# Kernel optimization log

Hardware: AMD Instinct MI355X
Metric: run time of the kernel (lower is better)

Reference implementation:

```python
"""Hybrid bidirectional encoder block (Hymba-style parallel head groups).

Each layer:
  n = RMSNorm(h)
  one combined input projection n @ w_in, columns partitioned into
    group A: 2-D neighbourhood attention (NATTEN style) q/k/v, 8 heads x 64
    group B: bidirectional gated linear attention (GLA, chunked) q/k (4 x 64),
             v and output gate r (4 x 128), two rank-16 decay-gate factors
             (one per scan direction)
  h = h + concat(A(n), B(n)) @ w_out
  h = h + squared-ReLU MLP(RMSNorm(h))
final RMSNorm.

Inputs: x (BATCH, SEQ, D_MODEL) float32 plus per-layer parameters stacked on a
leading DEPTH axis. Output: (BATCH, SEQ, D_MODEL).
Tokens form a grid: row = t // GRID_W, col = t % GRID_W.
"""
import jax, jax.numpy as jnp
from jax import lax
import numpy as np

D_MODEL = 1024
BATCH = 2
SEQ = 8192
DEPTH = 1

GRID_W = 64
NA_HEAD_DIM = 64
NA_WIDTH = D_MODEL // 2
NA_HEADS = NA_WIDTH // NA_HEAD_DIM
NA_KH = 8
NA_KW = 16
GLA_HEADS = 4
GLA_VAL_WIDTH = D_MODEL - NA_WIDTH
GLA_DV = GLA_VAL_WIDTH // GLA_HEADS
GLA_DK = GLA_DV // 2
GLA_KEY_WIDTH = GLA_HEADS * GLA_DK
GLA_GATE_RANK = 16
GLA_GATE_NORM = 16.0
GLA_CHUNK = 64
D_MIX = NA_WIDTH + GLA_VAL_WIDTH
D_FF = 4 * D_MODEL
IN_SPLITS = [NA_WIDTH, NA_WIDTH, NA_WIDTH,
             GLA_KEY_WIDTH, GLA_KEY_WIDTH, GLA_VAL_WIDTH, GLA_VAL_WIDTH,
             GLA_GATE_RANK, GLA_GATE_RANK]
D_IN = sum(IN_SPLITS)
EPS = 1e-6


def rmsnorm(x, g):
    xf = x.astype(jnp.float32)
    y = xf * lax.rsqrt(jnp.mean(xf * xf, axis=-1, keepdims=True) + EPS)
    return (y * g.astype(jnp.float32)).astype(x.dtype)


def neighbourhood_attention(q, k, v, rpb):
    """q,k,v: (B, T, H, dh); rpb: (H, 2*NA_KH-1, 2*NA_KW-1). Returns (B, T, H*dh)."""
    B, T, H, dh = q.shape
    R = T // GRID_W
    W = GRID_W
    KH = min(NA_KH, R)
    KW = NA_KW
    grid = lambda t: t.reshape(B, R, W, H, dh).transpose(0, 3, 1, 2, 4)
    qg, kg, vg = grid(q), grid(k), grid(v)
    rows = jnp.arange(R)
    row_start = jnp.clip(rows - KH // 2, 0, R - KH)
    row_idx = row_start[:, None] + jnp.arange(KH)[None, :]
    k_rows = kg[:, :, row_idx]
    v_rows = vg[:, :, row_idx]
    scores = jnp.einsum('bhrqd,bhrikd->bhrqik', qg, k_rows).astype(jnp.float32)
    scores = scores * (dh ** -0.5)
    dr_idx = row_idx - rows[:, None] + (NA_KH - 1)
    cols = jnp.arange(W)
    dc = cols[None, :] - cols[:, None]
    dc_idx = jnp.clip(dc, -(KW - 1), KW - 1) + (KW - 1)
    bias = rpb.astype(jnp.float32)[:, dr_idx[:, None, :, None], dc_idx[None, :, None, :]]
    col_start = jnp.clip(cols - KW // 2, 0, W - KW)
    in_win = (cols[None, :] >= col_start[:, None]) & (cols[None, :] < col_start[:, None] + KW)
    scores = jnp.where(in_win[None, None, None, :, None, :], scores + bias[None], -jnp.inf)
    p = jax.nn.softmax(scores.reshape(B, H, R, W, KH * W), axis=-1).reshape(B, H, R, W, KH, W)
    out = jnp.einsum('bhrqik,bhrikd->bhrqd', p.astype(v.dtype), v_rows)
    return out.transpose(0, 2, 3, 1, 4).reshape(B, T, H * dh)


def gla_chunked(q, k, v, log_a, strict):
    """One-direction chunked GLA. q,k,log_a: (B,H,T,dk); v: (B,H,T,dv).
    o_i = q_i^T S_i with S_i = sum_{j<=i (or j<i if strict)} (prod_{m=j+1..i} a_m) k_j v_j^T."""
    B, H, T, dk = q.shape
    dv = v.shape[-1]
    C = GLA_CHUNK
    N = T // C
    q = q.reshape(B, H, N, C, dk)
    k = k.reshape(B, H, N, C, dk)
    v = v.reshape(B, H, N, C, dv)
    b = jnp.cumsum(log_a.reshape(B, H, N, C, dk), axis=-2)
    q_dec = q * jnp.exp(b)
    k_inv = k * jnp.exp(-b)
    mask = jnp.tril(jnp.ones((C, C), dtype=bool), k=-1 if strict else 0)
    A = jnp.where(mask, jnp.einsum('bhnid,bhnjd->bhnij', q_dec, k_inv), 0.0)
    o_intra = jnp.einsum('bhnij,bhnje->bhnie', A, v)
    b_last = b[..., -1:, :]
    contrib = jnp.einsum('bhncd,bhnce->bhnde', k * jnp.exp(b_last - b), v)
    decay = jnp.exp(b_last[..., 0, :])

    def step(S, inp):
        g, c = inp
        return g[..., None] * S + c, S

    S0 = jnp.zeros((B, H, dk, dv), dtype=contrib.dtype)
    _, S_prev = lax.scan(step, S0, (jnp.moveaxis(decay, 2, 0), jnp.moveaxis(contrib, 2, 0)))
    S_prev = jnp.moveaxis(S_prev, 0, 2)
    o = o_intra + jnp.einsum('bhncd,bhnde->bhnce', q_dec, S_prev)
    return o.reshape(B, H, T, dv)


def bidirectional_gla(q, k, v, r, z_f, z_b, gu_f, gb_f, gu_b, gb_b, norm_g):
    """q,k: (B,T,Hk*dk); v,r: (B,T,H*dv); z_*: (B,T,rank). Returns (B,T,H*dv)."""
    B, T, _ = q.shape
    bhtd = lambda t, d: t.reshape(B, T, GLA_HEADS, d).transpose(0, 2, 1, 3)
    qh = bhtd(q, GLA_DK) * (GLA_DK ** -0.5)
    kh = bhtd(k, GLA_DK)
    vh = bhtd(v, GLA_DV)
    log_a_f = jax.nn.log_sigmoid((z_f @ gu_f + gb_f).astype(jnp.float32)) / GLA_GATE_NORM
    log_a_b = jax.nn.log_sigmoid((z_b @ gu_b + gb_b).astype(jnp.float32)) / GLA_GATE_NORM
    la_f = bhtd(log_a_f, GLA_DK)
    la_b = bhtd(log_a_b, GLA_DK)
    fwd = gla_chunked(qh, kh, vh, la_f, strict=False)
    flip = lambda t: jnp.flip(t, axis=2)
    bwd = flip(gla_chunked(flip(qh), flip(kh), flip(vh), flip(la_b), strict=True))
    o = (fwd + bwd).astype(v.dtype).transpose(0, 2, 1, 3)
    o = rmsnorm(o, norm_g) * jax.nn.silu(r.reshape(B, T, GLA_HEADS, GLA_DV))
    return o.reshape(B, T, GLA_VAL_WIDTH)


def hybrid_mixer(h, ln_g, w_in, rpb, gu_f, gb_f, gu_b, gb_b, norm_g, w_out):
    B, T, _ = h.shape
    n = rmsnorm(h, ln_g)
    proj = n @ w_in
    offsets = [int(o) for o in np.cumsum(IN_SPLITS)[:-1]]
    qa, ka, va, qg, kg, vg, rg, zf, zb = jnp.split(proj, offsets, axis=-1)
    na_heads = lambda t: t.reshape(B, T, NA_HEADS, NA_HEAD_DIM)
    y_na = neighbourhood_attention(na_heads(qa), na_heads(ka), na_heads(va), rpb)
    y_gla = bidirectional_gla(qg, kg, vg, rg, zf, zb, gu_f, gb_f, gu_b, gb_b, norm_g)
    return jnp.concatenate([y_na, y_gla], axis=-1) @ w_out


def sqrelu_mlp(h, ln_g, w1, w2):
    u = rmsnorm(h, ln_g) @ w1
    return jnp.square(jax.nn.relu(u)) @ w2


def setup_inputs(seed: int = 0) -> dict:
    key = jax.random.key(seed)
    ks = jax.random.split(key, 16)
    nrm = lambda k, shape, s: jax.random.normal(k, shape, jnp.float32) * s
    L = DEPTH
    return {
        "x": nrm(ks[0], (BATCH, SEQ, D_MODEL), 1.0),
        "ln_mix_g": 1.0 + nrm(ks[1], (L, D_MODEL), 0.02),
        "w_in": nrm(ks[2], (L, D_MODEL, D_IN), D_MODEL ** -0.5),
        "na_rpb": nrm(ks[3], (L, NA_HEADS, 2 * NA_KH - 1, 2 * NA_KW - 1), 0.02),
        "gla_gate_up_fwd": nrm(ks[4], (L, GLA_GATE_RANK, GLA_KEY_WIDTH), GLA_GATE_RANK ** -0.5),
        "gla_gate_bias_fwd": nrm(ks[5], (L, GLA_KEY_WIDTH), 0.1),
        "gla_gate_up_bwd": nrm(ks[6], (L, GLA_GATE_RANK, GLA_KEY_WIDTH), GLA_GATE_RANK ** -0.5),
        "gla_gate_bias_bwd": nrm(ks[7], (L, GLA_KEY_WIDTH), 0.1),
        "gla_norm_g": 1.0 + nrm(ks[8], (L, GLA_DV), 0.02),
        "w_out": nrm(ks[9], (L, D_MIX, D_MODEL), D_MIX ** -0.5),
        "ln_ff_g": 1.0 + nrm(ks[10], (L, D_MODEL), 0.02),
        "w_ff1": nrm(ks[11], (L, D_MODEL, D_FF), D_MODEL ** -0.5),
        "w_ff2": nrm(ks[12], (L, D_FF, D_MODEL), D_FF ** -0.5),
        "ln_final_g": 1.0 + nrm(ks[13], (D_MODEL,), 0.02),
    }


def reference(x, ln_mix_g, w_in, na_rpb, gla_gate_up_fwd, gla_gate_bias_fwd,
              gla_gate_up_bwd, gla_gate_bias_bwd, gla_norm_g, w_out,
              ln_ff_g, w_ff1, w_ff2, ln_final_g):
    h = x
    for l in range(DEPTH):
        h = h + hybrid_mixer(h, ln_mix_g[l], w_in[l], na_rpb[l],
                             gla_gate_up_fwd[l], gla_gate_bias_fwd[l],
                             gla_gate_up_bwd[l], gla_gate_bias_bwd[l],
                             gla_norm_g[l], w_out[l])
        h = h + sqrelu_mlp(h, ln_ff_g[l], w_ff1[l], w_ff2[l])
    return rmsnorm(h, ln_final_g)
```

## Files before the change

### kernel.hip

```cpp
#include <hip/hip_runtime.h>
#include <hip/hip_cooperative_groups.h>
#include <cstdio>
#include <cstdint>
#include <cmath>
namespace cg = cooperative_groups;
namespace pg8 {
#define PG8_LAS __attribute__((address_space(3)))
typedef unsigned short bf16_t;
typedef short bf16x8 __attribute__((ext_vector_type(8)));
typedef float f32x4 __attribute__((ext_vector_type(4)));
typedef unsigned u32x4 __attribute__((ext_vector_type(4)));
constexpr int BM = 256, BK = 64, HALF = 128, HTB = HALF * BK * 2  , STAGE_BYTES = 8 * HTB, NXCD = 8, WGM = 8;

__host__ __device__ __forceinline__ int lds_byte(int r, int c) { const int st = (r >> 4) * 2 + (c >> 5), rr = r & 15, cc = c & 31, ob = rr * 64 + cc * 2; return st * 1024 + (ob ^ (((ob >> 9) & 1) << 5)); }
__host__ __device__ __forceinline__ void stage_rc(int b, int& R, int& C) { const int st = b / 1024, sb = b % 1024, swz = sb ^ (((sb >> 9) & 1) << 5); R = (st >> 1) * 16 + swz / 64; C = (st & 1) * 32 + (swz % 64) / 2; }
__host__ __device__ __forceinline__ int perm32(int rho) { const int n = rho >> 4, i = rho & 15; return 8 * (i >> 2) + 4 * n + (i & 3); }

struct Unit { int pm, pn; };
struct Gemm { const bf16_t* A; const bf16_t* Bt; int M, N, K; };

struct StaticOrder {
    int nM, nN, nwg, G, c;
    __host__ __device__ void init(int M, int N, int G_, int c_) { nM = M / BM; nN = N / BM; nwg = nM * nN; G = G_; c = c_; }
    __host__ __device__ bool next(int i, Unit& u) const {
// ... 179 lines not shown
    const unsigned ldsw = (unsigned)wid * 1024u;
    const int aoff = lds_byte(wr * 64 + fr, fq * 8), boff = lds_byte(wc * 32 + fr, fq * 8);
#define PG8_SA(b, h) (((b) * 2 + (h)) * HTB)
#define PG8_SB(b, h) ((4 + (b) * 2 + (h)) * HTB)
#define PG8_STAGE(bufoff, gbase, voff) do { _Pragma("unroll") for (int _i = 0; _i < 2; ++_i) \
        __builtin_amdgcn_global_load_lds((const unsigned*)((const char*)(gbase) + (voff)[_i]), (PG8_LAS unsigned*)(lds + (bufoff) + ldsw + _i * 8192), 16, 0, 0); } while (0)
#define PG8_LDA(dst, b, h) do { _Pragma("unroll") for (int m = 0; m < 4; ++m) _Pragma("unroll") for (int k = 0; k < 2; ++k) dst[m][k] = *(const PG8_LAS bf16x8*)(lds + PG8_SA(b, h) + aoff + m * 2048 + k * 1024); } while (0)
#define PG8_LDB(dst, b, h) do { _Pragma("unroll") for (int n = 0; n < 2; ++n) _Pragma("unroll") for (int k = 0; k < 2; ++k) dst[n][k] = *(const PG8_LAS bf16x8*)(lds + PG8_SB(b, h) + boff + n * 2048 + k * 1024); } while (0)
#define PG8_MMA(ai, bj, At, Bt) do { __builtin_amdgcn_s_setprio(1); _Pragma("unroll") for (int m = 0; m < 4; ++m) _Pragma("unroll") for (int n = 0; n < 2; ++n) _Pragma("unroll") for (int k = 0; k < 2; ++k) \
        acc[ai][bj][m][n] = __builtin_amdgcn_mfma_f32_16x16x32_bf16(Bt[n][k], At[m][k], acc[ai][bj][m][n], 0, 0, 0); __builtin_amdgcn_s_setprio(0); } while (0)
#define PG8_WAIT_V(n) asm volatile("s_waitcnt vmcnt(" #n ")" ::: "memory")
#define PG8_WAIT_L(n) asm volatile("s_waitcnt lgkmcnt(" #n ")" ::: "memory")
#define PG8_BAR __builtin_amdgcn_s_barrier()
#define PG8_SCHED __builtin_amdgcn_sched_barrier(0)
    Unit cur, nxt; int ui = 0;
    if (!S.next(0, cur)) return;
    f32x4 acc[2][2][4][2];
#pragma unroll
    for (int a = 0; a < 2; ++a)
#pragma unroll
        for (int b = 0; b < 2; ++b)
#pragma unroll
            for (int m = 0; m < 4; ++m)
#pragma unroll
                for (int n = 0; n < 2; ++n) acc[a][b][m][n] = (f32x4){0.f, 0.f, 0.f, 0.f};
    bf16x8 At[4][2], B0[2][2], B1[2][2];
    const char* cA = (const char*)g.A + (size_t)cur.pm * tstep; const char* cB = (const char*)g.Bt + (size_t)cur.pn * tstep;
    S.a_ready(cur);
    if constexpr (SP2) {
        PG8_STAGE(PG8_SB(0, 0), cB, voffB); PG8_STAGE(PG8_SB(0, 1), cB + hstep, voffB); PG8_STAGE(PG8_SA(0, 0), cA, voffA); PG8_STAGE(PG8_SA(0, 1), cA + hstep, voffA);
        if (wr == 1) PG8_BAR;
        PG8_WAIT_V(2); PG8_BAR;
        PG8_STAGE(PG8_SB(1, 0), cB + kstep, voffB); PG8_STAGE(PG8_SA(1, 0), cA + kstep, voffA); PG8_STAGE(PG8_SB(1, 1), cB + hstep + kstep, voffB);
        PG8_WAIT_V(6); PG8_BAR;
    } else {
        PG8_STAGE(PG8_SB(0, 0), cB, voffB); PG8_STAGE(PG8_SA(0, 0), cA, voffA); PG8_STAGE(PG8_SB(0, 1), cB + hstep, voffB); PG8_STAGE(PG8_SA(0, 1), cA + hstep, voffA);
        if (wr == 1) PG8_BAR;
        PG8_WAIT_V(4); PG8_BAR;
        PG8_STAGE(PG8_SB(1, 0), cB + kstep, voffB); PG8_STAGE(PG8_SA(1, 0), cA + kstep, voffA); PG8_STAGE(PG8_SB(1, 1), cB + hstep + kstep, voffB);
        PG8_WAIT_V(6); PG8_BAR;
    }
    for (;;) {
        const bool has_next = S.next(ui + 1, nxt);
        const char* nA = has_next ? (const char*)g.A + (size_t)nxt.pm * tstep : cA; const char* nB = has_next ? (const char*)g.Bt + (size_t)nxt.pn * tstep : cB;
        for (int t = 0; t < nt; t += 2) {
            const bool last = (t == nt - 2);
            const char* a1 = cA + (size_t)(t + 1) * kstep;
            const char* a2 = last ? nA : cA + (size_t)(t + 2) * kstep; const char* b2 = last ? nB : cB + (size_t)(t + 2) * kstep;
            const char* a3 = a2 + kstep; const char* b3 = b2 + kstep;
            if (last && has_next) S.a_ready(nxt);
            if constexpr (SP2) {
            PG8_LDB(B0, 0, 0); PG8_LDB(B1, 0, 1); PG8_SCHED; PG8_LDA(At, 0, 0); PG8_STAGE(PG8_SA(1, 1), a1 + hstep, voffA);
            PG8_WAIT_V(8); PG8_WAIT_L(0); PG8_BAR; PG8_MMA(0, 0, At, B0); PG8_MMA(0, 1, At, B1); PG8_BAR; PG8_SCHED;
            PG8_LDA(At, 0, 1); PG8_STAGE(PG8_SB(0, 0), b2, voffB); PG8_STAGE(PG8_SB(0, 1), b2 + hstep, voffB); PG8_STAGE(PG8_SA(0, 0), a2, voffA);
            PG8_WAIT_V(8); PG8_WAIT_L(0); PG8_BAR; PG8_MMA(1, 0, At, B0); PG8_MMA(1, 1, At, B1); PG8_BAR; PG8_SCHED;
            PG8_LDB(B0, 1, 0); PG8_LDB(B1, 1, 1); PG8_SCHED; PG8_LDA(At, 1, 0); PG8_STAGE(PG8_SA(0, 1), a2 + hstep, voffA);
            PG8_WAIT_V(8); PG8_WAIT_L(0); PG8_BAR; PG8_MMA(0, 0, At, B0); PG8_MMA(0, 1, At, B1); PG8_BAR; PG8_SCHED;
            PG8_LDA(At, 1, 1); PG8_STAGE(PG8_SB(1, 0), b3, voffB); PG8_STAGE(PG8_SB(1, 1), b3 + hstep, voffB); PG8_STAGE(PG8_SA(1, 0), a3, voffA);
            PG8_WAIT_V(8); PG8_WAIT_L(0); PG8_BAR; PG8_MMA(1, 0, At, B0); PG8_MMA(1, 1, At, B1); PG8_BAR; PG8_SCHED;
            } else {
            PG8_LDB(B0, 0, 0); PG8_SCHED; PG8_LDA(At, 0, 0); PG8_STAGE(PG8_SA(1, 1), a1 + hstep, voffA);
            PG8_WAIT_L(8); PG8_BAR; PG8_WAIT_L(0); PG8_MMA(0, 0, At, B0); PG8_BAR; PG8_SCHED;
            PG8_LDB(B1, 0, 1); PG8_STAGE(PG8_SB(0, 0), b2, voffB);
            PG8_BAR; PG8_WAIT_L(0); PG8_MMA(0, 1, At, B1); PG8_BAR;
            PG8_LDA(At, 0, 1); PG8_STAGE(PG8_SA(0, 0), a2, voffA);
            PG8_BAR; PG8_WAIT_L(0); PG8_MMA(1, 0, At, B0); PG8_BAR; PG8_SCHED;
            PG8_STAGE(PG8_SB(0, 1), b2 + hstep, voffB);
            PG8_WAIT_V(6); PG8_BAR; PG8_MMA(1, 1, At, B1); PG8_BAR;
            PG8_LDB(B0, 1, 0); PG8_SCHED; PG8_LDA(At, 1, 0); PG8_STAGE(PG8_SA(0, 1), a2 + hstep, voffA);
            PG8_WAIT_L(8); PG8_BAR; PG8_WAIT_L(0); PG8_MMA(0, 0, At, B0); PG8_BAR; PG8_SCHED;
            PG8_LDB(B1, 1, 1); PG8_STAGE(PG8_SB(1, 0), b3, voffB);
            PG8_BAR; PG8_WAIT_L(0); PG8_MMA(0, 1, At, B1); PG8_BAR;
            PG8_LDA(At, 1, 1); PG8_STAGE(PG8_SA(1, 0), a3, voffA);
            PG8_BAR; PG8_WAIT_L(0); PG8_MMA(1, 0, At, B0); PG8_BAR; PG8_SCHED;
            PG8_STAGE(PG8_SB(1, 1), b3 + hstep, voffB);
            PG8_WAIT_V(6); PG8_BAR; PG8_MMA(1, 1, At, B1); PG8_BAR;
            }
        }
        if constexpr (ALIGN_EPI) { if (wr == 0) PG8_BAR; }
        if constexpr (!Epi::AFTER_DRAIN) { E(acc, cur, wr, wc, fr, fq); S.done(cur); }
        if (!has_next) break;
#pragma unroll
        for (int a = 0; a < 2; ++a)
#pragma unroll
            for (int b = 0; b < 2; ++b)
#pragma unroll
                for (int m = 0; m < 4; ++m)
#pragma unroll
                    for (int n = 0; n < 2; ++n) acc[a][b][m][n] = (f32x4){0.f, 0.f, 0.f, 0.f};
        cur = nxt; cA = nA; cB = nB; ++ui;
        if constexpr (ALIGN_EPI) { if (wr == 1) PG8_BAR; }
    }
    PG8_WAIT_V(0);
    if constexpr (!ALIGN_EPI) { if (wr == 0) PG8_BAR; }
    PG8_BAR;
    if constexpr (Epi::AFTER_DRAIN) { E.fused(acc, cur, wr, wc, fr, fq, lds, wid, lane); S.done(cur); }
#undef PG8_SA
#undef PG8_SB
#undef PG8_STAGE
#undef PG8_LDA
#undef PG8_LDB
#undef PG8_MMA
#undef PG8_WAIT_V
#undef PG8_WAIT_L
#undef PG8_BAR
#undef PG8_SCHED
}
}
#define GAS __attribute__((address_space(1)))
#define LAS __attribute__((address_space(3)))
typedef unsigned short bf16;
typedef unsigned v4u __attribute__((ext_vector_type(4)));
typedef unsigned v2u __attribute__((ext_vector_type(2)));
typedef float f32x4 __attribute__((ext_vector_type(4)));
typedef short bf16x8 __attribute__((ext_vector_type(8)));
typedef short s16x4 __attribute__((ext_vector_type(4)));

constexpr int NWAVES = 8, NTHR = 512;
constexpr int T = 8192, D = 1024, M = 16384, NPROJ = 3072, DIN = 3104, FF = 4096;
constexpr float EPS = 1e-6f;
constexpr int C_QA = 0, C_KA = 512, C_VA = 1024, C_QG = 1536, C_KG = 1792, C_VG = 2048, C_RG = 2560;

constexpr size_t MiB = 1u << 20;
constexpr size_t WS_SS2 = 0, WS_SS3 = 65536, WS_BAR = 131072, WS_PCNT = 131072 + 16384, WS_ZERO_BYTES = 32768, WS_DEC = 262144, WS_Z = 1 * MiB;
constexpr size_t WS_WIN = 4 * MiB, WS_WO = 11 * MiB, WS_W1 = 13 * MiB, WS_W2 = 21 * MiB;
constexpr size_t WS_XN = 32 * MiB, WS_Y = 32 * MiB, WS_PROJ = 64 * MiB, WS_CON = 160 * MiB, WS_SP = 224 * MiB;
constexpr size_t WS_HB = 64 * MiB, WS_ACT = 96 * MiB, WS_END = 256 * MiB;
constexpr int LDS_BYTES = 163840;

__device__ __forceinline__ unsigned f2bf(float f) { unsigned u = __builtin_bit_cast(unsigned, f); return (u + 0x7fffu + ((u >> 16) & 1u)) >> 16; }
__device__ __forceinline__ unsigned pk2(float lo, float hi) { return f2bf(lo) | (f2bf(hi) << 16); }
__device__ __forceinline__ float bf2f(unsigned short h) { return __builtin_bit_cast(float, (unsigned)h << 16); }
__device__ __forceinline__ float wave_sum(float v) {
#pragma unroll
    for (int o = 1; o < 64; o <<= 1) v += __shfl_xor(v, o);
    return v;
}
__device__ __forceinline__ f32x4 mfma16(bf16x8 x, bf16x8 y, f32x4 c) { return __builtin_amdgcn_mfma_f32_16x16x32_bf16(x, y, c, 0, 0, 0); }
typedef short v4i16_t __attribute__((ext_vector_type(4)));
__device__ __forceinline__ s16x4 tr4(const LAS unsigned char* p) { return __builtin_bit_cast(s16x4, __builtin_amdgcn_ds_read_tr16_b64_v4i16((LAS v4i16_t*)p)); }
__device__ __forceinline__ bf16x8 cat8(s16x4 a, s16x4 b) { bf16x8 r; r[0] = a[0]; r[1] = a[1]; r[2] = a[2]; r[3] = a[3]; r[4] = b[0]; r[5] = b[1]; r[6] = b[2]; r[7] = b[3]; return r; }
__device__ __forceinline__ bf16x8 pack8(f32x4 a, f32x4 b) {
    v4u w; w.x = pg8::cvt_pk_bf16(a[0], a[1]); w.y = pg8::cvt_pk_bf16(a[2], a[3]); w.z = pg8::cvt_pk_bf16(b[0], b[1]); w.w = pg8::cvt_pk_bf16(b[2], b[3]);
    return __builtin_bit_cast(bf16x8, w);
}

struct Frame {
    LAS unsigned char* lds;
    int tid, lane, wave, vcu, G;
};

__device__ __forceinline__ void p0_transpose_item(const float* W, int K, int N, bf16* WT, const float* gk, LAS float* scr, int item, int lane) {
    const int nblk = N / 32, kb = item / nblk, nb = item % nblk, k0 = 64 * kb, n0 = 32 * nb;
#pragma unroll 8
    for (int i = 0; i < 32; ++i) { const int kk = 2 * i + (lane >> 5); float v = W[(size_t)(k0 + kk) * N + n0 + (lane & 31)]; if (gk) v *= gk[k0 + kk]; scr[kk * 33 + (lane & 31)] = v; }
    asm volatile("s_waitcnt lgkmcnt(0)" ::: "memory");
    const int c = lane & 7;
#pragma unroll
    for (int j = 0; j < 4; ++j) { const int n = (lane >> 3) + 8 * j; const LAS float* s = scr + (8 * c) * 33 + n;
        v4u o; o.x = pk2(s[0 * 33], s[1 * 33]); o.y = pk2(s[2 * 33], s[3 * 33]); o.z = pk2(s[4 * 33], s[5 * 33]); o.w = pk2(s[6 * 33], s[7 * 33]);
        *(v4u*)(WT + (size_t)(n0 + n) * K + k0 + 8 * c) = o; }
    asm volatile("s_waitcnt lgkmcnt(0)" ::: "memory");
}
__device__ __forceinline__ void phase_prologue(const Frame& F, const float* x, const float* g_mix, const float* w_in, const float* w_out, const float* g_ff, const float* w1, const float* w2, unsigned char* ws) {
    LAS float* scr = (LAS float*)(F.lds + F.wave * 16384);
    const int gw = F.vcu * NWAVES + F.wave, NGW = F.G * NWAVES;
    constexpr int I_IN = (D / 64) * (DIN / 32), I_O = (D / 64) * (D / 32), I_1 = (D / 64) * (FF / 32), I_2 = (FF / 64) * (D / 32);
    constexpr int NITEMS = I_IN + I_O + I_1 + I_2;
    for (int it = gw; it < NITEMS; it += NGW) {
        int r = it;
        if (r < I_IN) { p0_transpose_item(w_in, D, DIN, (bf16*)(ws + WS_WIN), nullptr, scr, r, F.lane); continue; } r -= I_IN;
        if (r < I_O) { p0_transpose_item(w_out, D, D, (bf16*)(ws + WS_WO), nullptr, scr, r, F.lane); continue; } r -= I_O;
        if (r < I_1) { p0_transpose_item(w1, D, FF, (bf16*)(ws + WS_W1), g_ff, scr, r, F.lane); continue; } r -= I_1;
        p0_transpose_item(w2, FF, D, (bf16*)(ws + WS_W2), nullptr, scr, r, F.lane);
    }
    { float* ss = (float*)(ws + WS_SS2); for (int i = (F.vcu * NTHR + F.tid); i < 2 * M; i += F.G * NTHR) ss[i] = 0.f; }
    bf16* XN = (bf16*)(ws + WS_XN);
    f32x4 gv[4];
#pragma unroll
    for (int j = 0; j < 4; ++j) gv[j] = ((const f32x4*)g_mix)[F.lane + 64 * j];
    for (int m = gw; m < M; m += NGW) {
        const f32x4* xr = (const f32x4*)(x + (size_t)m * D) + F.lane;
        f32x4 v[4]; float s = 0.f;
#pragma unroll
        for (int j = 0; j < 4; ++j) { v[j] = xr[64 * j]; s += (v[j].x * v[j].x + v[j].y * v[j].y) + (v[j].z * v[j].z + v[j].w * v[j].w); }
        const float rs = 1.0f / sqrtf(wave_sum(s) * (1.f / D) + EPS);
        unsigned long long* o8 = (unsigned long long*)(XN + (size_t)m * D) + F.lane;
#pragma unroll
        for (int j = 0; j < 4; ++j) { const f32x4 o = v[j] * rs * gv[j]; o8[64 * j] = (unsigned long long)pk2(o.x, o.y) | ((unsigned long long)pk2(o.z, o.w) << 32); }
    }
}

__device__ __forceinline__ void phase_z(const Frame& F, const bf16* XN, const bf16* Wz, float* Z) {
    const int fr = F.lane & 15, fq = F.lane >> 4, mt = F.wave & 3, nt = F.wave >> 2;
    for (int rb = F.vcu; rb < M / 64; rb += F.G) {
        const bf16* ap = XN + (size_t)(rb * 64 + mt * 16 + fr) * D + 8 * fq;
        const bf16* bp = Wz + (size_t)(nt * 16 + fr) * D + 8 * fq;
        f32x4 acc = {0.f, 0.f, 0.f, 0.f};
#pragma unroll 8
        for (int ks = 0; ks < D / 32; ++ks) { const bf16x8 a = *(const bf16x8*)(ap + ks * 32), b = *(const bf16x8*)(bp + ks * 32); acc = mfma16(b, a, acc); }
        *(f32x4*)(Z + (size_t)(rb * 64 + mt * 16 + fr) * 32 + nt * 16 + 4 * fq) = acc;
    }
}

constexpr int NA_STR = 144, NA_VSTR = 136, NA_K_OFF = 0, NA_V_OFF = 512 * NA_STR, NA_RPB_OFF = NA_V_OFF + 512 * NA_VSTR, NA_X_OFF = NA_RPB_OFF + 1872, NA_X_PAIR = 18 * 256;
static_assert(NA_X_OFF + 4 * NA_X_PAIR <= LDS_BYTES - 64, "natten LDS map");
__device__ __forceinline__ void natten_compute(const Frame& F, const bf16x8 (&qf)[2], bf16* Y, int b, int h, int r, int rs) {
    LAS unsigned char* lds = F.lds;
    const size_t tokq0 = (size_t)b * T + r * 64;
    const int fr = F.lane & 15, fq = F.lane >> 4, jq = F.wave & 3, kh = F.wave >> 2;
    const int wc0 = (jq == 0) ? 0 : (jq == 1) ? 8 : (jq == 2) ? 24 : 32;
    f32x4 s[8];
#pragma unroll
    for (int il = 0; il < 4; ++il)
#pragma unroll
        for (int ct = 0; ct < 2; ++ct) {
            const LAS unsigned char* kp = lds + NA_K_OFF + (((rs + 4 * kh + il) & 7) * 64 + wc0 + 16 * ct + fr) * NA_STR + fq * 16;
            const bf16x8 k0 = *(const LAS bf16x8*)kp, k1 = *(const LAS bf16x8*)(kp + 64);
            f32x4 a = {0.f, 0.f, 0.f, 0.f}; a = mfma16(k0, qf[0], a); a = mfma16(k1, qf[1], a); s[il * 2 + ct] = a; }
    const int cq = 16 * jq + fr, cs = min(max(cq - 8, 0), 48);
    const LAS float* rp = (const LAS float*)(lds + NA_RPB_OFF);
    float mx = -INFINITY;
#pragma unroll
    for (int il = 0; il < 4; ++il) { const int dr = rs + 4 * kh + il - r + 7;
#pragma unroll
        for (int ct = 0; ct < 2; ++ct)
#pragma unroll
            for (int e = 0; e < 4; ++e) { const int ck = wc0 + 16 * ct + 4 * fq + e; const bool in = (ck >= cs) && (ck < cs + 16);
                const int dc = min(max(ck - cq + 15, 0), 30);
                const float v = in ? s[il * 2 + ct][e] * 0.125f + rp[dr * 31 + dc] : -INFINITY; s[il * 2 + ct][e] = v; mx = fmaxf(mx, v); } }
    mx = fmaxf(mx, __shfl_xor(mx, 16)); mx = fmaxf(mx, __shfl_xor(mx, 32));
    float l = 0.f;
#pragma unroll
    for (int t = 0; t < 8; ++t)
#pragma unroll
        for (int e = 0; e < 4; ++e) { const float p = __expf(s[t][e] - mx); s[t][e] = p; l += p; }
    l += __shfl_xor(l, 16); l += __shfl_xor(l, 32);
    f32x4 o[4];
#pragma unroll
    for (int dt = 0; dt < 4; ++dt) o[dt] = (f32x4){0.f, 0.f, 0.f, 0.f};
#pragma unroll
    for (int il = 0; il < 4; ++il) { const bf16x8 pb = pack8(s[2 * il], s[2 * il + 1]);
#pragma unroll
        for (int dt = 0; dt < 4; ++dt) {
            const LAS unsigned char* vp = lds + NA_V_OFF + (((rs + 4 * kh + il) & 7) * 64 + wc0 + 4 * fq + (fr >> 2)) * NA_VSTR + (16 * dt + 4 * (fr & 3)) * 2;
            const bf16x8 x = cat8(tr4(vp), tr4(vp + 16 * NA_VSTR)); o[dt] = mfma16(x, pb, o[dt]); } }
    LAS float* xch = (LAS float*)(lds + NA_X_OFF + jq * NA_X_PAIR) + F.lane;
    if (kh == 1) {
#pragma unroll
        for (int dt = 0; dt < 4; ++dt)
#pragma unroll
            for (int e = 0; e < 4; ++e) xch[(dt * 4 + e) * 64] = o[dt][e];
        xch[16 * 64] = mx; xch[17 * 64] = l;
    }
    __syncthreads();
    if (kh == 0) {
        const float m1 = xch[16 * 64], l1 = xch[17 * 64], m = fmaxf(mx, m1), a0 = __expf(mx - m), a1 = __expf(m1 - m), inv = 1.0f / (a0 * l + a1 * l1), c0 = a0 * inv, c1 = a1 * inv;
#pragma unroll
        for (int dt = 0; dt < 4; ++dt) { float ov[4];
#pragma unroll
            for (int e = 0; e < 4; ++e) ov[e] = o[dt][e] * c0 + xch[(dt * 4 + e) * 64] * c1;
            v2u w; w.x = pg8::cvt_pk_bf16(ov[0], ov[1]); w.y = pg8::cvt_pk_bf16(ov[2], ov[3]);
            *(v2u*)(Y + (tokq0 + 16 * jq + fr) * D + h * 64 + 16 * dt + 4 * fq) = w; }
    }
}
__device__ __forceinline__ void natten_wg(const Frame& F, const bf16* PROJ, const float* rpb, bf16* Y, int wgi) {
    LAS unsigned char* lds = F.lds;
    const int bh = wgi >> 4, r0 = 8 * (wgi & 15), h = bh & 7, b = bh >> 3;
    const int fr = F.lane & 15, fq = F.lane >> 4, jq = F.wave & 3;
    const bf16* qbase = PROJ + ((size_t)b * T + 16 * jq + fr) * NPROJ + C_QA + h * 64 + 8 * fq;
    bf16x8 qf[2], qn[2];
    { const bf16* qp = qbase + (size_t)r0 * 64 * NPROJ; qf[0] = *(const bf16x8*)qp; qf[1] = *(const bf16x8*)(qp + 32); }
    { const int rs0 = min(max(r0 - 4, 0), 120);
#pragma unroll
      for (int it = 0; it < 8; ++it) { const int id = F.tid + NTHR * it, key = id >> 3, ch = id & 7, row = rs0 + (key >> 6), col = key & 63;
        const bf16* src = PROJ + ((size_t)b * T + row * 64 + col) * NPROJ + C_KA + h * 64 + ch * 8;
        const v4u kv = *(const v4u*)src, vv = *(const v4u*)(src + (C_VA - C_KA));
        const int kk = (row & 7) * 64 + col;
        *(LAS v4u*)(lds + NA_K_OFF + kk * NA_STR + ch * 16) = kv; *(LAS v2u*)(lds + NA_V_OFF + kk * NA_VSTR + ch * 16) = (v2u){vv.x, vv.y}; *(LAS v2u*)(lds + NA_V_OFF + kk * NA_VSTR + ch * 16 + 8) = (v2u){vv.z, vv.w}; } }
    if (F.tid < 465) ((LAS float*)(lds + NA_RPB_OFF))[F.tid] = rpb[h * 465 + F.tid];
    __syncthreads();
    for (int rr = 0; rr < 8; ++rr) {
        const int r = r0 + rr, rs = min(max(r - 4, 0), 120), rsn = min(max(r - 3, 0), 120);
        const bool more = rr < 7, slide = more && (rsn != rs);
        v4u nk = {0u, 0u, 0u, 0u}, nv = {0u, 0u, 0u, 0u};
        if (more) { const bf16* qp = qbase + (size_t)(r + 1) * 64 * NPROJ; qn[0] = *(const bf16x8*)qp; qn[1] = *(const bf16x8*)(qp + 32); }
        if (slide) { const int col = F.tid >> 3, ch = F.tid & 7; const bf16* src = PROJ + ((size_t)b * T + (rsn + 7) * 64 + col) * NPROJ + C_KA + h * 64 + ch * 8; nk = *(const v4u*)src; nv = *(const v4u*)(src + (C_VA - C_KA)); }
        natten_compute(F, qf, Y, b, h, r, rs);
        __syncthreads();
        if (slide) { const int col = F.tid >> 3, ch = F.tid & 7, kk = (((rsn + 7) & 7) * 64) + col; *(LAS v4u*)(lds + NA_K_OFF + kk * NA_STR + ch * 16) = nk;
            *(LAS v2u*)(lds + NA_V_OFF + kk * NA_VSTR + ch * 16) = (v2u){nv.x, nv.y}; *(LAS v2u*)(lds + NA_V_OFF + kk * NA_VSTR + ch * 16 + 8) = (v2u){nv.z, nv.w}; }
        if (more) { qf[0] = qn[0]; qf[1] = qn[1]; }
        __syncthreads();
    }
}

constexpr int GL_Z = 0, GL_GU = 8192, GL_GB = 16384, GL_GT = 16896, GL_I0 = 20992;
constexpr int IS = 144, IMG = 64 * IS;
constexpr int VS = 272, VIMG = 64 * VS;
constexpr int GL_QF = GL_I0, GL_QB = GL_I0 + IMG, GL_KF = GL_I0 + 2 * IMG, GL_KB = GL_I0 + 3 * IMG, GL_V = GL_I0 + 4 * IMG, GL_SF = GL_V + VIMG, GL_SB = GL_SF + VIMG;
static_assert(GL_SB + VIMG <= LDS_BYTES, "GLA LDS map");
__device__ __forceinline__ float logsig(float x) { return fminf(x, 0.f) - __logf(1.0f + __expf(-fabsf(x))); }

__device__ __forceinline__ void gla_gate_core(const Frame& F, float (&bf)[8], float (&bb)[8], float& totf, float& totb) {
    LAS unsigned char* lds = F.lds; const int tid = F.tid, d = tid & 63, g = F.wave;
    const LAS float* Zl = (const LAS float*)(lds + GL_Z); const LAS float* GU = (const LAS float*)(lds + GL_GU); const LAS float* GB = (const LAS float*)(lds + GL_GB);
    float uf[16], ub[16];
#pragma unroll
    for (int rr = 0; rr < 16; ++rr) { uf[rr] = GU[rr * 64 + d]; ub[rr] = GU[1024 + rr * 64 + d]; }
    const float gf0 = GB[d], gb0 = GB[64 + d];
    float laf[8], lab[8];
#pragma unroll
    for (int j = 0; j < 8; ++j) { const int c = 8 * g + j; float pf = gf0, pb = gb0;
#pragma unroll
        for (int r4 = 0; r4 < 4; ++r4) { const f32x4 zf = *(const LAS f32x4*)(Zl + c * 32 + 4 * r4), zb = *(const LAS f32x4*)(Zl + c * 32 + 16 + 4 * r4);
#pragma unroll
            for (int e = 0; e < 4; ++e) { pf += zf[e] * uf[4 * r4 + e]; pb += zb[e] * ub[4 * r4 + e]; } }
        laf[j] = logsig(pf) * (1.0f / 16.0f); lab[j] = logsig(pb) * (1.0f / 16.0f); }
    float run = 0.f;
#pragma unroll
    for (int j = 0; j < 8; ++j) { run += laf[j]; bf[j] = run; }
    float runb = 0.f;
#pragma unroll
    for (int j = 7; j >= 0; --j) { runb += lab[j]; bb[j] = runb; }
    LAS float* GT = (LAS float*)(lds + GL_GT);
    GT[g * 64 + d] = run; GT[512 + g * 64 + d] = runb;
    __syncthreads();
    float of = 0.f, ob = 0.f; totf = 0.f; totb = 0.f;
#pragma unroll
    for (int gp = 0; gp < 8; ++gp) { const float a = GT[gp * 64 + d], c = GT[512 + gp * 64 + d]; totf += a; totb += c; if (gp < g) of += a; if (gp > g) ob += c; }
#pragma unroll
    for (int j = 0; j < 8; ++j) { bf[j] += of; bb[j] += ob; }
}
__device__ __forceinline__ void stage_img128(LAS unsigned char* dst, const bf16* src, size_t row_stride, int tid) {
#pragma unroll
    for (int it = 0; it < 2; ++it) { const int id = tid + NTHR * it, row = id >> 4, ch = id & 15; *(LAS v4u*)(dst + row * VS + ch * 16) = *(const v4u*)(src + (size_t)row * row_stride + ch * 8); }
}

struct GlaAFetch { unsigned short kraw[8], qraw[8]; v4u v[2]; f32x4 z, gu; float gb; };
__device__ __forceinline__ void gla_a_fetch(GlaAFetch& R, const Frame& F, const bf16* PROJ, const float* Z, const float* guf, const float* gbf, const float* gub, const float* gbb, int unit) {
    const int tid = F.tid, d = tid & 63, g = F.wave;
    const int n = unit & 127, bh = unit >> 7, h = bh & 3, b = bh >> 2; const size_t t0 = (size_t)b * T + 64 * n;
#pragma unroll
    for (int j = 0; j < 8; ++j) { const bf16* p = PROJ + (t0 + 8 * g + j) * NPROJ + h * 64 + d; R.qraw[j] = p[C_QG]; R.kraw[j] = p[C_KG]; }
#pragma unroll
    for (int it = 0; it < 2; ++it) { const int id = tid + NTHR * it, row = id >> 4, ch = id & 15; R.v[it] = *(const v4u*)(PROJ + (t0 + row) * NPROJ + C_VG + h * 128 + ch * 8); }
    R.z = *(const f32x4*)(Z + t0 * 32 + tid * 4);
    { const int idx = tid * 4, dir = idx >> 10, rr = (idx >> 6) & 15, dd = idx & 63; R.gu = *(const f32x4*)((dir ? gub : guf) + rr * 256 + h * 64 + dd); }
    R.gb = (tid < 128) ? ((tid >> 6) ? gbb : gbf)[h * 64 + (tid & 63)] : 0.f;
}
__device__ __forceinline__ void phase_gla_a(const Frame& F, const bf16* PROJ, const float* Z, const float* guf, const float* gbf, const float* gub, const float* gbb, float* CON, float* DEC, bf16* IMGS) {
    LAS unsigned char* lds = F.lds; const int tid = F.tid, d = tid & 63, g = F.wave;
    GlaAFetch R;
    int unit = F.vcu;
    if (unit < 1024) gla_a_fetch(R, F, PROJ, Z, guf, gbf, gub, gbb, unit);
    for (; unit < 1024; unit += F.G) {
        unsigned short kraw[8], qraw[8];
#pragma unroll
        for (int j = 0; j < 8; ++j) { kraw[j] = R.kraw[j]; qraw[j] = R.qraw[j]; }
#pragma unroll
        for (int it = 0; it < 2; ++it) { const int id = tid + NTHR * it, row = id >> 4, ch = id & 15; *(LAS v4u*)(lds + GL_V + row * VS + ch * 16) = R.v[it]; }
        *(LAS f32x4*)(lds + GL_Z + tid * 16) = R.z; *(LAS f32x4*)(lds + GL_GU + tid * 16) = R.gu;
        if (tid < 128) ((LAS float*)(lds + GL_GB))[tid] = R.gb;
        __syncthreads();
        if (unit + F.G < 1024) gla_a_fetch(R, F, PROJ, Z, guf, gbf, gub, gbb, unit + F.G);
        float bf[8], bb[8], totf, totb;
        gla_gate_core(F, bf, bb, totf, totb);
        const float decf = __expf(totf), decb = __expf(totb);
        bf16* im = IMGS + (size_t)unit * 16384 + d;
#pragma unroll
        for (int j = 0; j < 8; ++j) { const float k = bf2f(kraw[j]), q = bf2f(qraw[j]) * 0.125f; const int c = 8 * g + j;
            const float ef = __expf(bf[j]), eb = __expf(bb[j]), rf = 1.0f / ef, rb = 1.0f / eb, kif = k * rf, kib = k * rb;
            *(LAS unsigned short*)(lds + GL_KF + c * IS + d * 2) = (unsigned short)f2bf(kif * decf);
            *(LAS unsigned short*)(lds + GL_KB + c * IS + d * 2) = (unsigned short)f2bf(kib * decb);
            im[c * 64] = (bf16)f2bf(q * ef); im[4096 + c * 64] = (bf16)f2bf(kif); im[8192 + c * 64] = (bf16)f2bf(q * eb); im[12288 + c * 64] = (bf16)f2bf(kib); }
        if (g == 0) { DEC[(size_t)unit * 64 + d] = decf; DEC[(size_t)(1024 + unit) * 64 + d] = decb; }
        __syncthreads();
        const int fr = F.lane & 15, fq = F.lane >> 4, dir = F.wave >> 2, dt = F.wave & 3;
        const LAS unsigned char* kimg = lds + (dir ? GL_KB : GL_KF);
        bf16x8 yk[2];
#pragma unroll
        for (int s = 0; s < 2; ++s) { const LAS unsigned char* p = kimg + (32 * s + 4 * fq + (fr >> 2)) * IS + (16 * dt + 4 * (fr & 3)) * 2; yk[s] = cat8(tr4(p), tr4(p + 16 * IS)); }
        float* cbase = CON + ((size_t)(dir * 1024 + unit) * 64 + 16 * dt + fr) * 128 + 4 * fq;
#pragma unroll
        for (int et = 0; et < 8; ++et) { f32x4 acc = {0.f, 0.f, 0.f, 0.f};
#pragma unroll
            for (int s = 0; s < 2; ++s) { const LAS unsigned char* p = lds + GL_V + (32 * s + 4 * fq + (fr >> 2)) * VS + (16 * et + 4 * (fr & 3)) * 2; acc = mfma16(cat8(tr4(p), tr4(p + 16 * VS)), yk[s], acc); }
            *(f32x4*)(cbase + 16 * et) = acc; }
        __syncthreads();
    }
}

__device__ __forceinline__ void phase_scan(const Frame& F, const float* __restrict__ CON, const float* __restrict__ DEC, bf16* __restrict__ SP) {
    for (int chain = F.vcu * NTHR + F.tid; chain < 2 * 8 * 64 * 128; chain += F.G * NTHR) {
        const int e = chain & 127, d = (chain >> 7) & 63, bh = (chain >> 13) & 7, dir = chain >> 16;
        const size_t ubase = (size_t)dir * 1024 + bh * 128;
        const float* con = CON + (ubase * 64 + d) * 128 + e; const float* dec = DEC + ubase * 64 + d; bf16* sp = SP + (ubase * 64 + d) * 128 + e;
        float S = 0.f;
        for (int nb = 0; nb < 16; ++nb) { float c[8], gg[8];
#pragma unroll
            for (int u = 0; u < 8; ++u) { const int n = nb * 8 + u, ne = dir ? 127 - n : n; c[u] = con[(size_t)ne * 8192]; gg[u] = dec[ne * 64]; }
#pragma unroll
            for (int u = 0; u < 8; ++u) { const int n = nb * 8 + u, ne = dir ? 127 - n : n; sp[(size_t)ne * 8192] = (bf16)f2bf(S); S = gg[u] * S + c[u]; } }
    }
}

struct GlaCFetch { v4u im[4], v[2], sf[2], sb[2]; };
__device__ __forceinline__ void gla_c_fetch(GlaCFetch& R, const bf16* PROJ, const bf16* SP, const bf16* IMGS, int unit, int tid) {
    const int n = unit & 127, bh = unit >> 7, h = bh & 3, b = bh >> 2; const size_t t0 = (size_t)b * T + 64 * n;
#pragma unroll
    for (int k = 0; k < 4; ++k) R.im[k] = *(const v4u*)(IMGS + (size_t)unit * 16384 + k * 4096 + tid * 8);
#pragma unroll
    for (int it = 0; it < 2; ++it) { const int id = tid + NTHR * it, row = id >> 4, ch = id & 15;
        R.v[it] = *(const v4u*)(PROJ + (t0 + row) * NPROJ + C_VG + h * 128 + ch * 8);
        R.sf[it] = *(const v4u*)(SP + (size_t)unit * 8192 + row * 128 + ch * 8);
        R.sb[it] = *(const v4u*)(SP + (size_t)(1024 + unit) * 8192 + row * 128 + ch * 8); }
}
__device__ __forceinline__ void gla_c_commit(const GlaCFetch& R, LAS unsigned char* lds, int tid) {
    { const int row = tid >> 3, ch = tid & 7, o = row * IS + ch * 16;
      *(LAS v4u*)(lds + GL_QF + o) = R.im[0]; *(LAS v4u*)(lds + GL_KF + o) = R.im[1]; *(LAS v4u*)(lds + GL_QB + o) = R.im[2]; *(LAS v4u*)(lds + GL_KB + o) = R.im[3]; }
#pragma unroll
    for (int it = 0; it < 2; ++it) { const int id = tid + NTHR * it, row = id >> 4, ch = id & 15, o = row * VS + ch * 16;
        *(LAS v4u*)(lds + GL_V + o) = R.v[it]; *(LAS v4u*)(lds + GL_SF + o) = R.sf[it]; *(LAS v4u*)(lds + GL_SB + o) = R.sb[it]; }
}
__device__ __forceinline__ void gla_c_compute(const Frame& F, const bf16* PROJ, const float* norm_g, bf16* Y, int unit) {
    LAS unsigned char* lds = F.lds;
    const int n = unit & 127, bh = unit >> 7, h = bh & 3, b = bh >> 2; const size_t t0 = (size_t)b * T + 64 * n;
    if (F.wave < 4) {
        const int fr = F.lane & 15, fq = F.lane >> 4, it = F.wave;
        const int i = 16 * it + fr;
        const bf16* rp = PROJ + (t0 + i) * NPROJ + C_RG + h * 128 + 4 * fq; bf16* yp = Y + (t0 + i) * D + 512 + h * 128 + 4 * fq;
        v2u rw[8];
#pragma unroll
        for (int et = 0; et < 8; ++et) rw[et] = *(const v2u*)(rp + 16 * et);
        bf16x8 yqf[2], yqb[2];
#pragma unroll
        for (int s = 0; s < 2; ++s) { const int off = (16 * it + fr) * IS + (32 * s + 8 * fq) * 2; yqf[s] = *(const LAS bf16x8*)(lds + GL_QF + off); yqb[s] = *(const LAS bf16x8*)(lds + GL_QB + off); }
        f32x4 a[4];
#pragma unroll
        for (int jt = 0; jt < 4; ++jt) { f32x4 af = {0.f, 0.f, 0.f, 0.f}, ab = {0.f, 0.f, 0.f, 0.f};
#pragma unroll
            for (int s = 0; s < 2; ++s) { const int off = (16 * jt + fr) * IS + (32 * s + 8 * fq) * 2;
                af = mfma16(*(const LAS bf16x8*)(lds + GL_KF + off), yqf[s], af); ab = mfma16(*(const LAS bf16x8*)(lds + GL_KB + off), yqb[s], ab); }
#pragma unroll
            for (int e = 0; e < 4; ++e) { const int j = 16 * jt + 4 * fq + e; a[jt][e] = (j <= i) ? af[e] : ab[e]; } }
        f32x4 o[8];
#pragma unroll
        for (int et = 0; et < 8; ++et) o[et] = (f32x4){0.f, 0.f, 0.f, 0.f};
#pragma unroll
        for (int s = 0; s < 2; ++s) { const bf16x8 pb = pack8(a[2 * s], a[2 * s + 1]);
#pragma unroll
            for (int et = 0; et < 8; ++et) { const LAS unsigned char* p = lds + GL_V + (32 * s + 4 * fq + (fr >> 2)) * VS + (16 * et + 4 * (fr & 3)) * 2; o[et] = mfma16(cat8(tr4(p), tr4(p + 16 * VS)), pb, o[et]); } }
#pragma unroll
        for (int s = 0; s < 2; ++s)
#pragma unroll
            for (int et = 0; et < 8; ++et) { const int off = (32 * s + 8 * fq + (fr >> 2)) * VS + (16 * et + 4 * (fr & 3)) * 2;
                o[et] = mfma16(cat8(tr4(lds + GL_SF + off), tr4(lds + GL_SF + off + 4 * VS)), yqf[s], o[et]);
                o[et] = mfma16(cat8(tr4(lds + GL_SB + off), tr4(lds + GL_SB + off + 4 * VS)), yqb[s], o[et]); }
        float ss = 0.f;
#pragma unroll
        for (int et = 0; et < 8; ++et) ss += (o[et][0] * o[et][0] + o[et][1] * o[et][1]) + (o[et][2] * o[et][2] + o[et][3] * o[et][3]);
        ss += __shfl_xor(ss, 16); ss += __shfl_xor(ss, 32);
        const float rs = 1.0f / sqrtf(ss * (1.0f / 128.0f) + EPS);
#pragma unroll
        for (int et = 0; et < 8; ++et) { const f32x4 gn = *(const f32x4*)(norm_g + 16 * et + 4 * fq);
            float rv[4] = {__builtin_bit_cast(float, rw[et].x << 16), __builtin_bit_cast(float, rw[et].x & 0xffff0000u), __builtin_bit_cast(float, rw[et].y << 16), __builtin_bit_cast(float, rw[et].y & 0xffff0000u)};
            float ov[4];
#pragma unroll
            for (int e = 0; e < 4; ++e) { const float sg = rv[e] / (1.0f + __expf(-rv[e])); ov[e] = o[et][e] * rs * gn[e] * sg; }
            v2u w; w.x = pg8::cvt_pk_bf16(ov[0], ov[1]); w.y = pg8::cvt_pk_bf16(ov[2], ov[3]); *(v2u*)(yp + 16 * et) = w; }
    }
}
__device__ __forceinline__ void phase_gla_c(const Frame& F, const bf16* PROJ, const bf16* SP, const bf16* IMGS, const float* norm_g, bf16* Y) {
    GlaCFetch R;
    int u = F.vcu;
    if (u < 1024) gla_c_fetch(R, PROJ, SP, IMGS, u, F.tid);
    for (; u < 1024; u += F.G) {
        gla_c_commit(R, F.lds, F.tid);
        __syncthreads();
        if (u + F.G < 1024) gla_c_fetch(R, PROJ, SP, IMGS, u + F.G, F.tid);
        gla_c_compute(F, PROJ, norm_g, Y, u);
        __syncthreads();
    }
}

__device__ __forceinline__ void phase_final(const Frame& F, float* out, const float* ss, const float* g) {
    const int gw = F.vcu * NWAVES + F.wave, NGW = F.G * NWAVES;
    f32x4 gv[4];
#pragma unroll
    for (int j = 0; j < 4; ++j) gv[j] = ((const f32x4*)g)[F.lane + 64 * j];
    for (int m = gw; m < M; m += NGW) { f32x4* xr = (f32x4*)(out + (size_t)m * D) + F.lane; const float rs = 1.0f / sqrtf(ss[m] * (1.f / D) + EPS);
#pragma unroll
        for (int j = 0; j < 4; ++j) xr[64 * j] = xr[64 * j] * rs * gv[j]; }
}

#define XB_TMO      128
#define XB_XCNT(j)  (256  + 64 * (j))
#define XB_XSUB(j)  (1280 + 64 * (j))
#define XB_XGEN(j)  (2304 + 64 * (j))
#define XB_TOP      3328
#define XB_TOPGEN   3392
#define XCD_BAR_WORDS 3456
#define XB_SPIN_CAP (1u << 18)

__device__ __forceinline__ unsigned xb_ld(unsigned* p)              { return __hip_atomic_load(p, __ATOMIC_RELAXED, __HIP_MEMORY_SCOPE_AGENT); }
__device__ __forceinline__ unsigned xb_add(unsigned* p, unsigned v) { return __hip_atomic_fetch_add(p, v, __ATOMIC_RELAXED, __HIP_MEMORY_SCOPE_AGENT); }
__device__ __forceinline__ unsigned xb_xcc_id() { return (unsigned)__builtin_amdgcn_s_getreg((3 << 11) | 20) & 0xFu; }
#define XB_SPIN(cond, bar) do { unsigned _sp = 0; while (cond) { __builtin_amdgcn_s_sleep(1); \
    if ((++_sp & 255u) == 0u) { if (xb_ld(&(bar)[XB_TMO])) break; if (_sp > XB_SPIN_CAP) { atomicAdd(&(bar)[XB_TMO], 1u); break; } } } } while (0)

struct XcdBarrier {
    unsigned* bar; unsigned x;
    volatile LAS unsigned* st;
};

__device__ __forceinline__ XcdBarrier xcd_barrier_post(unsigned* bar, volatile LAS unsigned* st) {
    XcdBarrier b; b.bar = bar; b.x = xb_xcc_id(); b.st = st;
    if (threadIdx.x == 0) (void)xb_add(&bar[XB_XCNT(b.x)], 1u);
    return b;
}
__device__ __forceinline__ void xcd_barrier_complete(unsigned* bar, unsigned x, unsigned& nloc, unsigned& nx) {
    const unsigned G = gridDim.x * gridDim.y * gridDim.z;
    unsigned sum, cnt, mine, sp = 0u;
    for (;;) {
        sum = 0u; cnt = 0u; mine = 0u;
#pragma unroll
        for (unsigned j = 0; j < 16; ++j) { const unsigned c = xb_ld(&bar[XB_XCNT(j)]); sum += c; cnt += (c > 0u) ? 1u : 0u; mine = (j == x) ? c : mine; }
        if (sum == G) break;
        __builtin_amdgcn_s_sleep(1);
        if ((++sp & 255u) == 0u) { if (xb_ld(&bar[XB_TMO])) break; if (sp > XB_SPIN_CAP) { atomicAdd(&bar[XB_TMO], 1u); break; } }
    }
    nloc = mine > 0u ? mine : 1u; nx = cnt > 0u ? cnt : 1u;
}

__device__ __forceinline__ void xcd_barrier(const XcdBarrier& b) {
    asm volatile("s_waitcnt vmcnt(0)" ::: "memory");
    __syncthreads();
    if (threadIdx.x == 0) {
        unsigned* bar = b.bar;
        __builtin_amdgcn_s_waitcnt(0);
        unsigned nloc = b.st[0], nx = b.st[1];
        if (nloc == 0u) { xcd_barrier_complete(bar, b.x, nloc, nx); b.st[0] = nloc; b.st[1] = nx; }
        const unsigned old = xb_add(&bar[XB_XSUB(b.x)], 1u);
        const unsigned gen = old / nloc;
        if (old + 1u == (gen + 1u) * nloc) {
            __builtin_amdgcn_fence(__ATOMIC_RELEASE, "agent");
            asm volatile("s_waitcnt vmcnt(0)" ::: "memory");
            const unsigned og = xb_add(&bar[XB_TOP], 1u);
            const unsigned tg = og / nx;
            if (og + 1u == (tg + 1u) * nx) xb_add(&bar[XB_TOPGEN], 1u);
            else XB_SPIN(xb_ld(&bar[XB_TOPGEN]) == tg, bar);
            __builtin_amdgcn_fence(__ATOMIC_ACQUIRE, "agent");
            xb_add(&bar[XB_XGEN(b.x)], 1u);
            asm volatile("s_waitcnt vmcnt(0)" ::: "memory");
        } else {
            XB_SPIN(xb_ld(&bar[XB_XGEN(b.x)]) == gen, bar);
// ... 129 lines not shown
```

Before: 628.6 us.

## Batch prologue rows, split-K the Z projection, and fold NATTEN slide into compute

Several independent tweaks to a persistent megakernel. The weight transpose unroll rises from 8 to 16, and the RMSNorm prologue now processes four rows per wave with interleaved shuffle reductions to expose more memory-level parallelism. The gate projection phase_z is restructured as split-K across 8 waves with an LDS reduction, so each wave loads its K slice once instead of streaming all of K. The NATTEN sliding-window K/V LDS write moves inside natten_compute after its existing barrier, dropping one __syncthreads per row. The scan loop batches 16 loads instead of 8. Risks include higher register pressure, plus extra barriers and LDS traffic in phase_z.

Result: no change. 621.4 us (-1.1%).

```diff
diff --git a/kernel.hip b/kernel.hip
--- a/kernel.hip
+++ b/kernel.hip
@@ -355,7 +355,7 @@
 
 __device__ __forceinline__ void p0_transpose_item(const float* W, int K, int N, bf16* WT, const float* gk, LAS float* scr, int item, int lane) {
     const int nblk = N / 32, kb = item / nblk, nb = item % nblk, k0 = 64 * kb, n0 = 32 * nb;
-#pragma unroll 8
+#pragma unroll 16
     for (int i = 0; i < 32; ++i) { const int kk = 2 * i + (lane >> 5); float v = W[(size_t)(k0 + kk) * N + n0 + (lane & 31)]; if (gk) v *= gk[k0 + kk]; scr[kk * 33 + (lane & 31)] = v; }
     asm volatile("s_waitcnt lgkmcnt(0)" ::: "memory");
     const int c = lane & 7;
@@ -382,33 +382,64 @@
     f32x4 gv[4];
 #pragma unroll
     for (int j = 0; j < 4; ++j) gv[j] = ((const f32x4*)g_mix)[F.lane + 64 * j];
-    for (int m = gw; m < M; m += NGW) {
-        const f32x4* xr = (const f32x4*)(x + (size_t)m * D) + F.lane;
-        f32x4 v[4]; float s = 0.f;
-#pragma unroll
-        for (int j = 0; j < 4; ++j) { v[j] = xr[64 * j]; s += (v[j].x * v[j].x + v[j].y * v[j].y) + (v[j].z * v[j].z + v[j].w * v[j].w); }
-        const float rs = 1.0f / sqrtf(wave_sum(s) * (1.f / D) + EPS);
-        unsigned long long* o8 = (unsigned long long*)(XN + (size_t)m * D) + F.lane;
-#pragma unroll
-        for (int j = 0; j < 4; ++j) { const f32x4 o = v[j] * rs * gv[j]; o8[64 * j] = (unsigned long long)pk2(o.x, o.y) | ((unsigned long long)pk2(o.z, o.w) << 32); }
+    for (int m0 = gw; m0 < M; m0 += 4 * NGW) {
+        f32x4 v[4][4]; float s[4];
+#pragma unroll
+        for (int q = 0; q < 4; ++q) { const int m = min(m0 + q * NGW, M - 1); const f32x4* xr = (const f32x4*)(x + (size_t)m * D) + F.lane;
+#pragma unroll
+            for (int j = 0; j < 4; ++j) v[q][j] = xr[64 * j]; }
+#pragma unroll
+        for (int q = 0; q < 4; ++q) { float t = 0.f;
+#pragma unroll
+            for (int j = 0; j < 4; ++j) t += (v[q][j].x * v[q][j].x + v[q][j].y * v[q][j].y) + (v[q][j].z * v[q][j].z + v[q][j].w * v[q][j].w);
+            s[q] = t; }
+#pragma unroll
+        for (int o = 1; o < 64; o <<= 1) {
+#pragma unroll
+            for (int q = 0; q < 4; ++q) s[q] += __shfl_xor(s[q], o); }
+#pragma unroll
+        for (int q = 0; q < 4; ++q) { const int m = m0 + q * NGW; if (m < M) { const float rs = 1.0f / sqrtf(s[q] * (1.f / D) + EPS);
+            unsigned long long* o8 = (unsigned long long*)(XN + (size_t)m * D) + F.lane;
+#pragma unroll
+            for (int j = 0; j < 4; ++j) { const f32x4 o = v[q][j] * rs * gv[j]; o8[64 * j] = (unsigned long long)pk2(o.x, o.y) | ((unsigned long long)pk2(o.z, o.w) << 32); } } }
     }
 }
 
 __device__ __forceinline__ void phase_z(const Frame& F, const bf16* XN, const bf16* Wz, float* Z) {
-    const int fr = F.lane & 15, fq = F.lane >> 4, mt = F.wave & 3, nt = F.wave >> 2;
+    const int fr = F.lane & 15, fq = F.lane >> 4, w = F.wave;
+    LAS float* red = (LAS float*)F.lds;
     for (int rb = F.vcu; rb < M / 64; rb += F.G) {
-        const bf16* ap = XN + (size_t)(rb * 64 + mt * 16 + fr) * D + 8 * fq;
-        const bf16* bp = Wz + (size_t)(nt * 16 + fr) * D + 8 * fq;
-        f32x4 acc = {0.f, 0.f, 0.f, 0.f};
-#pragma unroll 8
-        for (int ks = 0; ks < D / 32; ++ks) { const bf16x8 a = *(const bf16x8*)(ap + ks * 32), b = *(const bf16x8*)(bp + ks * 32); acc = mfma16(b, a, acc); }
-        *(f32x4*)(Z + (size_t)(rb * 64 + mt * 16 + fr) * 32 + nt * 16 + 4 * fq) = acc;
+        bf16x8 a[4][4], b[2][4];
+#pragma unroll
+        for (int mt = 0; mt < 4; ++mt)
+#pragma unroll
+            for (int ks = 0; ks < 4; ++ks) a[mt][ks] = *(const bf16x8*)(XN + (size_t)(rb * 64 + mt * 16 + fr) * D + 128 * w + ks * 32 + 8 * fq);
+#pragma unroll
+        for (int nt = 0; nt < 2; ++nt)
+#pragma unroll
+            for (int ks = 0; ks < 4; ++ks) b[nt][ks] = *(const bf16x8*)(Wz + (size_t)(nt * 16 + fr) * D + 128 * w + ks * 32 + 8 * fq);
+#pragma unroll
+        for (int mt = 0; mt < 4; ++mt)
+#pragma unroll
+            for (int nt = 0; nt < 2; ++nt) { f32x4 acc = {0.f, 0.f, 0.f, 0.f};
+#pragma unroll
+                for (int ks = 0; ks < 4; ++ks) acc = mfma16(b[nt][ks], a[mt][ks], acc);
+                *(LAS f32x4*)(red + ((w * 8 + mt * 2 + nt) * 64 + F.lane) * 4) = acc; }
+        __syncthreads();
+        { const int t = F.tid & 7, ln = F.tid >> 3 & 63;
+          const int tile = F.tid >> 6, lane = F.tid & 63; (void)t; (void)ln;
+          f32x4 sacc = {0.f, 0.f, 0.f, 0.f};
+#pragma unroll
+          for (int ww = 0; ww < 8; ++ww) sacc += *(const LAS f32x4*)(red + ((ww * 8 + tile) * 64 + lane) * 4);
+          const int mt = tile >> 1, nt = tile & 1, lfr = lane & 15, lfq = lane >> 4;
+          *(f32x4*)(Z + (size_t)(rb * 64 + mt * 16 + lfr) * 32 + nt * 16 + 4 * lfq) = sacc; }
+        __syncthreads();
     }
 }
 
 constexpr int NA_STR = 144, NA_VSTR = 136, NA_K_OFF = 0, NA_V_OFF = 512 * NA_STR, NA_RPB_OFF = NA_V_OFF + 512 * NA_VSTR, NA_X_OFF = NA_RPB_OFF + 1872, NA_X_PAIR = 18 * 256;
 static_assert(NA_X_OFF + 4 * NA_X_PAIR <= LDS_BYTES - 64, "natten LDS map");
-__device__ __forceinline__ void natten_compute(const Frame& F, const bf16x8 (&qf)[2], bf16* Y, int b, int h, int r, int rs) {
+__device__ __forceinline__ void natten_compute(const Frame& F, const bf16x8 (&qf)[2], bf16* Y, int b, int h, int r, int rs, bool slide, int newrow, const v4u& nk, const v4u& nv) {
     LAS unsigned char* lds = F.lds;
     const size_t tokq0 = (size_t)b * T + r * 64;
     const int fr = F.lane & 15, fq = F.lane >> 4, jq = F.wave & 3, kh = F.wave >> 2;
@@ -457,6 +488,8 @@
         xch[16 * 64] = mx; xch[17 * 64] = l;
     }
     __syncthreads();
+    if (slide) { const int col = F.tid >> 3, ch = F.tid & 7, kk = ((newrow & 7) * 64) + col; *(LAS v4u*)(lds + NA_K_OFF + kk * NA_STR + ch * 16) = nk;
+        *(LAS v2u*)(lds + NA_V_OFF + kk * NA_VSTR + ch * 16) = (v2u){nv.x, nv.y}; *(LAS v2u*)(lds + NA_V_OFF + kk * NA_VSTR + ch * 16 + 8) = (v2u){nv.z, nv.w}; }
     if (kh == 0) {
         const float m1 = xch[16 * 64], l1 = xch[17 * 64], m = fmaxf(mx, m1), a0 = __expf(mx - m), a1 = __expf(m1 - m), inv = 1.0f / (a0 * l + a1 * l1), c0 = a0 * inv, c1 = a1 * inv;
 #pragma unroll
@@ -489,10 +522,7 @@
         v4u nk = {0u, 0u, 0u, 0u}, nv = {0u, 0u, 0u, 0u};
         if (more) { const bf16* qp = qbase + (size_t)(r + 1) * 64 * NPROJ; qn[0] = *(const bf16x8*)qp; qn[1] = *(const bf16x8*)(qp + 32); }
         if (slide) { const int col = F.tid >> 3, ch = F.tid & 7; const bf16* src = PROJ + ((size_t)b * T + (rsn + 7) * 64 + col) * NPROJ + C_KA + h * 64 + ch * 8; nk = *(const v4u*)src; nv = *(const v4u*)(src + (C_VA - C_KA)); }
-        natten_compute(F, qf, Y, b, h, r, rs);
-        __syncthreads();
-        if (slide) { const int col = F.tid >> 3, ch = F.tid & 7, kk = (((rsn + 7) & 7) * 64) + col; *(LAS v4u*)(lds + NA_K_OFF + kk * NA_STR + ch * 16) = nk;
-            *(LAS v2u*)(lds + NA_V_OFF + kk * NA_VSTR + ch * 16) = (v2u){nv.x, nv.y}; *(LAS v2u*)(lds + NA_V_OFF + kk * NA_VSTR + ch * 16 + 8) = (v2u){nv.z, nv.w}; }
+        natten_compute(F, qf, Y, b, h, r, rs, slide, rsn + 7, nk, nv);
         if (more) { qf[0] = qn[0]; qf[1] = qn[1]; }
         __syncthreads();
     }
@@ -600,11 +630,11 @@
         const size_t ubase = (size_t)dir * 1024 + bh * 128;
         const float* con = CON + (ubase * 64 + d) * 128 + e; const float* dec = DEC + ubase * 64 + d; bf16* sp = SP + (ubase * 64 + d) * 128 + e;
         float S = 0.f;
-        for (int nb = 0; nb < 16; ++nb) { float c[8], gg[8];
-#pragma unroll
-            for (int u = 0; u < 8; ++u) { const int n = nb * 8 + u, ne = dir ? 127 - n : n; c[u] = con[(size_t)ne * 8192]; gg[u] = dec[ne * 64]; }
-#pragma unroll
-            for (int u = 0; u < 8; ++u) { const int n = nb * 8 + u, ne = dir ? 127 - n : n; sp[(size_t)ne * 8192] = (bf16)f2bf(S); S = gg[u] * S + c[u]; } }
+        for (int nb = 0; nb < 8; ++nb) { float c[16], gg[16];
+#pragma unroll
+            for (int u = 0; u < 16; ++u) { const int n = nb * 16 + u, ne = dir ? 127 - n : n; c[u] = con[(size_t)ne * 8192]; gg[u] = dec[ne * 64]; }
+#pragma unroll
+            for (int u = 0; u < 16; ++u) { const int n = nb * 16 + u, ne = dir ? 127 - n : n; sp[(size_t)ne * 8192] = (bf16)f2bf(S); S = gg[u] * S + c[u]; } }
     }
 }
 
```
